# Kernel optimization log

Measured on AMD Instinct MI355X. Metric: run time of the kernel, lower is better.

Reference implementation:

```python
"""Hybrid interleaved decoder trunk: DEPTH pre-RMSNorm residual layers whose token mixer
cycles (layer i uses mixer i mod 3) retention -> chunked causal gMLP -> forgetting attention,
each followed by a dense SwiGLU FFN. All mixers are causal.

Inputs: x (BATCH, SEQ, D_MODEL) float32, positions (BATCH, SEQ) int32, and per-mixer
parameter stacks whose leading axis counts the layers that use that mixer.
Output: (BATCH, SEQ, D_MODEL).
"""
import jax
import jax.numpy as jnp
from jax import lax

D_MODEL = 2048
BATCH = 2
SEQ = 4096
DEPTH = 4

N_MIXERS = 3
CHUNK = 128
EPS = 1e-6

RET_HEADS = 8
RET_DK = D_MODEL // RET_HEADS
RET_DV = 2 * D_MODEL // RET_HEADS
RET_IN = 2 * RET_HEADS * RET_DK + 2 * RET_HEADS * RET_DV
ROPE_BASE = 10000.0

GMLP_DFFN = 6 * D_MODEL
GMLP_HALF = GMLP_DFFN // 2
GMLP_GROUPS = 8
GMLP_GW = GMLP_HALF // GMLP_GROUPS

FOX_HEADS = 16
FOX_HD = D_MODEL // FOX_HEADS
FOX_IN = 4 * FOX_HEADS * FOX_HD + FOX_HEADS

FFN_HIDDEN = -(-8 * D_MODEL // (3 * 256)) * 256

N_RET = (DEPTH + N_MIXERS - 1) // N_MIXERS
N_GMLP = (DEPTH + N_MIXERS - 2) // N_MIXERS
N_FOX = DEPTH // N_MIXERS


def rms_norm(x, g):
    xf = x.astype(jnp.float32)
    y = xf * lax.rsqrt(jnp.mean(xf * xf, axis=-1, keepdims=True) + EPS)
    return (y * g.astype(jnp.float32)).astype(x.dtype)


def standardize(x):
    xf = x.astype(jnp.float32)
    xc = xf - jnp.mean(xf, axis=-1, keepdims=True)
    return xc * lax.rsqrt(jnp.mean(xc * xc, axis=-1, keepdims=True) + EPS)


def rotary(t, positions):
    half = t.shape[-1] // 2
    inv_freq = ROPE_BASE ** (-jnp.arange(half, dtype=jnp.float32) / half)
    ang = positions.astype(jnp.float32)[:, :, None, None] * inv_freq
    cos, sin = jnp.cos(ang), jnp.sin(ang)
    t1, t2 = t[..., :half], t[..., half:]
    return jnp.concatenate([t1 * cos - t2 * sin, t2 * cos + t1 * sin], axis=-1)


def retention_mixer(h, positions, w_in, gn_g, w_out):
    """Multi-scale retention, chunkwise-recurrent form."""
    f32 = jnp.float32
    B, S, _ = h.shape
    H, dk, dv, C = RET_HEADS, RET_DK, RET_DV, CHUNK
    nc = S // C
    proj = h @ w_in
    q, k, v, g = jnp.split(proj, [H * dk, 2 * H * dk, 2 * H * dk + H * dv], axis=-1)
    q = rotary(q.astype(f32).reshape(B, S, H, dk), positions)
    k = rotary(k.astype(f32).reshape(B, S, H, dk), positions) * (dk ** -0.5)
    v = v.astype(f32).reshape(B, S, H, dv)

    def to_chunks(t):
        return t.reshape(B, nc, C, H, t.shape[-1]).transpose(1, 0, 3, 2, 4)

    log_gamma = jnp.log1p(-jnp.exp2(-5.0 - jnp.arange(H, dtype=f32)))
    idx = jnp.arange(C, dtype=f32)
    dist = idx[:, None] - idx[None, :]
    decay_in = jnp.where(dist >= 0,
                         jnp.exp(jnp.maximum(dist, 0.0)[None] * log_gamma[:, None, None]),
                         0.0)
    q_decay = jnp.exp((idx + 1.0)[None, :] * log_gamma[:, None])[..., None]
    k_decay = jnp.exp((C - 1.0 - idx)[None, :] * log_gamma[:, None])[..., None]
    chunk_decay = jnp.exp(C * log_gamma)[:, None, None]

    def step(state, xs):
        qi, ki, vi = xs
        scores = jnp.einsum('bhnd,bhmd->bhnm', qi, ki) * decay_in
        inner = jnp.einsum('bhnm,bhme->bhne', scores, vi)
        cross = jnp.einsum('bhnd,bhde->bhne', qi, state) * q_decay
        state = state * chunk_decay + jnp.einsum('bhmd,bhme->bhde', ki * k_decay, vi)
        return state, inner + cross

    state0 = jnp.zeros((B, H, dk, dv), f32)
    _, o = lax.scan(step, state0, (to_chunks(q), to_chunks(k), to_chunks(v)))
    o = o.transpose(1, 0, 3, 2, 4).reshape(B, S, H, dv)
    o = standardize(o).reshape(B, S, H * dv) * gn_g.astype(f32)
    y = jax.nn.silu(g.astype(f32)) * o
    return y.astype(h.dtype) @ w_out


def gmlp_mixer(h, w_in, ln_g, ln_b, w_s, b_s, w_out):
    """Spatial gating u * (W_s v + b) with causal 128x128 W_s per channel group, per chunk."""
    f32 = jnp.float32
    B, S, _ = h.shape
    G, gw, C = GMLP_GROUPS, GMLP_GW, CHUNK
    nc = S // C
    z = jax.nn.gelu(h @ w_in, approximate=False)
    u, v = jnp.split(z, 2, axis=-1)
    v = (standardize(v) * ln_g.astype(f32) + ln_b.astype(f32)).astype(h.dtype)
    v = v.reshape(B, nc, C, G, gw)
    w_causal = jnp.tril(w_s)
    mixed = jnp.einsum('gts,bnsgc->bntgc', w_causal, v) + b_s.T[None, None, :, :, None]
    y = u * mixed.reshape(B, S, GMLP_HALF)
    return y @ w_out


def fox_mixer(h, w_in, b_f, qn_g, kn_g, w_out):
    """Forgetting attention: softmax(q.k/sqrt(d) + c_t - c_s), c = cumsum log sigmoid forget gate."""
    f32 = jnp.float32
    B, S, _ = h.shape
    H, hd, C = FOX_HEADS, FOX_HD, CHUNK
    D = H * hd
    nb = S // C
    proj = h @ w_in
    q, k, v, g, f_logit = jnp.split(proj, [D, 2 * D, 3 * D, 4 * D], axis=-1)
    q = rms_norm(q.reshape(B, S, H, hd), qn_g).astype(f32)
    k = rms_norm(k.reshape(B, S, H, hd), kn_g).astype(f32)
    v = v.reshape(B, S, H, hd).astype(f32)
    log_f = jax.nn.log_sigmoid(f_logit.astype(f32) + b_f.astype(f32))
    c = jnp.cumsum(log_f, axis=1)
    scale = hd ** -0.5
    q_blocks = q.reshape(B, nb, C, H, hd).transpose(1, 0, 3, 2, 4)
    c_blocks = c.reshape(B, nb, C, H).transpose(1, 0, 3, 2)
    k_all = k.transpose(0, 2, 1, 3)
    v_all = v.transpose(0, 2, 1, 3)
    c_keys = c.transpose(0, 2, 1)
    key_pos = jnp.arange(S)

    def attend_block(args):
        qi, ci, bi = args
        q_pos = bi * C + jnp.arange(C)
        logits = (jnp.einsum('bhqd,bhkd->bhqk', qi, k_all) * scale
                  + (ci[..., :, None] - c_keys[:, :, None, :]))
        logits = jnp.where(key_pos[None, :] <= q_pos[:, None], logits, -jnp.inf)
        p = jax.nn.softmax(logits, axis=-1)
        return jnp.einsum('bhqk,bhkd->bhqd', p, v_all)

    o = lax.map(attend_block, (q_blocks, c_blocks, jnp.arange(nb)))
    o = o.transpose(1, 0, 3, 2, 4).reshape(B, S, D)
    y = jax.nn.sigmoid(g.astype(f32)) * o
    return y.astype(h.dtype) @ w_out


def swiglu(h, w_gate, w_up, w_down):
    return (jax.nn.silu(h @ w_gate) * (h @ w_up)) @ w_down


def _normal(key, shape, scale):
    return jax.random.normal(key, shape, jnp.float32) * scale


def setup_inputs(seed: int = 0) -> dict:
    key = jax.random.key(seed)
    ks = jax.random.split(key, 24)
    D = D_MODEL
    out_scale = (2.0 * DEPTH) ** -0.5
    return {
        "x": _normal(ks[0], (BATCH, SEQ, D), 1.0),
        "positions": jnp.broadcast_to(jnp.arange(SEQ, dtype=jnp.int32), (BATCH, SEQ)),
        "mix_norm_g": 1.0 + _normal(ks[1], (DEPTH, D), 0.1),
        "ffn_norm_g": 1.0 + _normal(ks[2], (DEPTH, D), 0.1),
        "ret_w_in": _normal(ks[3], (N_RET, D, RET_IN), D ** -0.5),
        "ret_gn_g": 1.0 + _normal(ks[4], (N_RET, RET_HEADS * RET_DV), 0.1),
        "ret_w_out": _normal(ks[5], (N_RET, RET_HEADS * RET_DV, D), (RET_HEADS * RET_DV) ** -0.5 * out_scale),
        "gmlp_w_in": _normal(ks[6], (N_GMLP, D, GMLP_DFFN), D ** -0.5),
        "gmlp_ln_g": 1.0 + _normal(ks[7], (N_GMLP, GMLP_HALF), 0.1),
        "gmlp_ln_b": _normal(ks[8], (N_GMLP, GMLP_HALF), 0.1),
        "gmlp_w_s": _normal(ks[9], (N_GMLP, GMLP_GROUPS, CHUNK, CHUNK), 0.5 * CHUNK ** -0.5),
        "gmlp_b_s": 1.0 + _normal(ks[10], (N_GMLP, GMLP_GROUPS, CHUNK), 0.1),
        "gmlp_w_out": _normal(ks[11], (N_GMLP, GMLP_HALF, D), GMLP_HALF ** -0.5 * out_scale),
        "fox_w_in": _normal(ks[12], (N_FOX, D, FOX_IN), D ** -0.5),
        "fox_b_f": jax.random.uniform(ks[13], (N_FOX, FOX_HEADS), jnp.float32, 1.0, 5.0),
        "fox_qn_g": 1.0 + _normal(ks[14], (N_FOX, FOX_HD), 0.1),
        "fox_kn_g": 1.0 + _normal(ks[15], (N_FOX, FOX_HD), 0.1),
        "fox_w_out": _normal(ks[16], (N_FOX, D, D), D ** -0.5 * out_scale),
        "ffn_w_gate": _normal(ks[17], (DEPTH, D, FFN_HIDDEN), D ** -0.5),
        "ffn_w_up": _normal(ks[18], (DEPTH, D, FFN_HIDDEN), D ** -0.5),
        "ffn_w_down": _normal(ks[19], (DEPTH, FFN_HIDDEN, D), FFN_HIDDEN ** -0.5 * out_scale),
    }


def reference(x, positions, mix_norm_g, ffn_norm_g,
              ret_w_in, ret_gn_g, ret_w_out,
              gmlp_w_in, gmlp_ln_g, gmlp_ln_b, gmlp_w_s, gmlp_b_s, gmlp_w_out,
              fox_w_in, fox_b_f, fox_qn_g, fox_kn_g, fox_w_out,
              ffn_w_gate, ffn_w_up, ffn_w_down):
    for i in range(DEPTH):
        kind, j = i % N_MIXERS, i // N_MIXERS
        h = rms_norm(x, mix_norm_g[i])
        if kind == 0:
            y = retention_mixer(h, positions, ret_w_in[j], ret_gn_g[j], ret_w_out[j])
        elif kind == 1:
            y = gmlp_mixer(h, gmlp_w_in[j], gmlp_ln_g[j], gmlp_ln_b[j],
                           gmlp_w_s[j], gmlp_b_s[j], gmlp_w_out[j])
        else:
            y = fox_mixer(h, fox_w_in[j], fox_b_f[j], fox_qn_g[j], fox_kn_g[j], fox_w_out[j])
        x = x + y
        h = rms_norm(x, ffn_norm_g[i])
        x = x + swiglu(h, ffn_w_gate[i], ffn_w_up[i], ffn_w_down[i])
    return x
```

## Files before the change

kernel.hip:

```cpp
#include <hip/hip_runtime.h>
#include <cstdio>
#include <cstdint>
#include <cmath>
namespace pg8 {
#define PG8_LAS __attribute__((address_space(3)))
typedef unsigned short bf16_t;
typedef short bf16x8 __attribute__((ext_vector_type(8)));
typedef float f32x4 __attribute__((ext_vector_type(4)));
typedef unsigned u32x4 __attribute__((ext_vector_type(4)));
constexpr int BM = 256, BK = 64, HALF = 128, HTB = HALF * BK * 2  , STAGE_BYTES = 8 * HTB, NXCD = 8, WGM = 8;

__host__ __device__ __forceinline__ int lds_byte(int r, int c) { const int st = (r >> 4) * 2 + (c >> 5), rr = r & 15, cc = c & 31, ob = rr * 64 + cc * 2; return st * 1024 + (ob ^ (((ob >> 9) & 1) << 5)); }
__host__ __device__ __forceinline__ void stage_rc(int b, int& R, int& C) { const int st = b / 1024, sb = b % 1024, swz = sb ^ (((sb >> 9) & 1) << 5); R = (st >> 1) * 16 + swz / 64; C = (st & 1) * 32 + (swz % 64) / 2; }
__host__ __device__ __forceinline__ int perm32(int rho) { const int n = rho >> 4, i = rho & 15; return 8 * (i >> 2) + 4 * n + (i & 3); }

struct Unit { int pm, pn; };
struct Gemm { const bf16_t* A; const bf16_t* Bt; int M, N, K; };

struct StaticOrder {
    int nM, nN, nwg, G, c;
    __host__ __device__ void init(int M, int N, int G_, int c_) { nM = M / BM; nN = N / BM; nwg = nM * nN; G = G_; c = c_; }
    __host__ __device__ bool next(int i, Unit& u) const {
        const long L = (long)i * G + c; if (L >= nwg) return false;
        int wgid = (int)L; { const int q = nwg / NXCD, r = nwg % NXCD, xcd = wgid % NXCD, off = wgid / NXCD; wgid = (xcd < r ? xcd * (q + 1) : r * (q + 1) + (xcd - r) * q) + off; }
        const int nig = WGM * nN, gid = wgid / nig, fm = gid * WGM, gsz = (nM - fm) < WGM ? (nM - fm) : WGM;
        u.pm = fm + ((wgid % nig) % gsz); u.pn = (wgid % nig) / gsz; return true;
    }
    __device__ __forceinline__ void a_ready(const Unit&) const {}
    __device__ __forceinline__ void done(const Unit&) const {}
};

__device__ __forceinline__ unsigned cvt_pk_bf16(float lo, float hi) { unsigned r; asm volatile("v_cvt_pk_bf16_f32 %0, %1, %2" : "=v"(r) : "v"(lo), "v"(hi)); return r; }
typedef float f32x2 __attribute__((ext_vector_type(2)));
__device__ __forceinline__ f32x2 gelu_pk(f32x2 v) {
    const f32x2 av = __builtin_elementwise_abs(v), d = av * 0.2316418882f + 1.0f;
    f32x2 t; t.x = __builtin_amdgcn_rcpf(d.x); t.y = __builtin_amdgcn_rcpf(d.y);
    f32x2 q = t * 0.5307027145f + (-0.7265760135f); q = q * t + 0.7107068705f; q = q * t + (-0.142248368f); q = q * t + 0.127414796f; q = q * t;
    const f32x2 s = (v * v) * (-0.72134752044f);
    f32x2 e; e.x = __builtin_amdgcn_exp2f(s.x); e.y = __builtin_amdgcn_exp2f(s.y);
    const f32x2 m = v * (q * e), r = v - m;
    f32x2 o; o.x = v.x < 0.f ? m.x : r.x; o.y = v.y < 0.f ? m.y : r.y; return o;
}

typedef float f32x2v __attribute__((ext_vector_type(2)));
typedef __bf16 bf16x2v __attribute__((ext_vector_type(2)));
__device__ __forceinline__ unsigned cvtpk(float lo, float hi) { f32x2v v = {lo, hi}; bf16x2v b = __builtin_convertvector(v, bf16x2v); return __builtin_bit_cast(unsigned, b); }
__device__ __forceinline__ u32x4 pack8(const f32x4 a, const f32x4 b) { u32x4 w; w.x = cvtpk(a[0], a[1]); w.y = cvtpk(a[2], a[3]); w.z = cvtpk(b[0], b[1]); w.w = cvtpk(b[2], b[3]); return w; }
__device__ __forceinline__ float fast_sigmoid(float x) { return __builtin_amdgcn_rcpf(1.0f + __builtin_amdgcn_exp2f(-1.44269504f * x)); }

struct EpiRes {
    static constexpr bool PERM = true, AFTER_DRAIN = false;
    const float* base; float* out; bf16_t* xb; float* rs; int ldc;
    __device__ __forceinline__ void operator()(const f32x4 (&acc)[2][2][4][2], const Unit& u, int wr, int wc, int fr, int fq) const {
        const int row0 = u.pm * BM + wr * 64 + fr, col0 = u.pn * BM + wc * 32 + 8 * fq;
#pragma unroll
        for (int ai = 0; ai < 2; ++ai)
#pragma unroll
            for (int m = 0; m < 4; ++m) { const int row = row0 + ai * HALF + m * 16; const size_t off = (size_t)row * ldc + col0; float ss = 0.f;
#pragma unroll
                for (int bj = 0; bj < 2; ++bj) { const f32x4 b0 = *(const f32x4*)(base + off + bj * HALF), b1 = *(const f32x4*)(base + off + bj * HALF + 4);
                    const f32x4 x0 = b0 + acc[ai][bj][m][0], x1 = b1 + acc[ai][bj][m][1];
                    *(f32x4*)(out + off + bj * HALF) = x0; *(f32x4*)(out + off + bj * HALF + 4) = x1;
                    *(u32x4*)(xb + off + bj * HALF) = pack8(x0, x1);
                    ss += (x0[0] * x0[0] + x0[1] * x0[1]) + (x0[2] * x0[2] + x0[3] * x0[3]) + (x1[0] * x1[0] + x1[1] * x1[1]) + (x1[2] * x1[2] + x1[3] * x1[3]); }
                ss += __shfl_xor(ss, 16); ss += __shfl_xor(ss, 32);
                if (rs != nullptr && fq == 0) __hip_atomic_fetch_add(rs + row, ss, __ATOMIC_RELAXED, __HIP_MEMORY_SCOPE_AGENT);
                if (m & 1) asm volatile("" ::: "memory"); }
    }
};
__device__ __forceinline__ float row_rstd(const float* rs, int row) { return 1.0f / sqrtf(rs[row] * (1.0f / 2048.0f) + 1e-6f); }
struct RsOrder : StaticOrder {
    const float* rs; PG8_LAS float* tab; mutable float pend; mutable int nready;
    __device__ __forceinline__ void a_ready(const Unit& u) const {
        if (threadIdx.x < 256) { pend = rs[u.pm * BM + threadIdx.x];
            if (nready == 0) tab[threadIdx.x] = 1.0f / sqrtf(pend * (1.0f / 2048.0f) + 1e-6f); }
        ++nready;
    }
    __device__ __forceinline__ void done(const Unit&) const {
        if (threadIdx.x < 256) tab[((nready - 1) & 1) * 256 + threadIdx.x] = 1.0f / sqrtf(pend * (1.0f / 2048.0f) + 1e-6f);
    }
};
struct EpiSwiglu {
    static constexpr bool PERM = true, AFTER_DRAIN = false;
    bf16_t* O; int ldc; const PG8_LAS float* tab; mutable int ui;
    __device__ __forceinline__ void operator()(const f32x4 (&acc)[2][2][4][2], const Unit& u, int wr, int wc, int fr, int fq) const {
        const int row0 = u.pm * BM + wr * 64 + fr, col0 = u.pn * HALF + wc * 32 + 8 * fq;
#pragma unroll
        for (int ai = 0; ai < 2; ++ai)
#pragma unroll
            for (int m = 0; m < 4; ++m) { bf16_t* rowp = O + (size_t)(row0 + ai * HALF + m * 16) * ldc + col0; const float r = tab[(ui & 1) * 256 + wr * 64 + fr + ai * HALF + m * 16];
                f32x4 v0, v1;
#pragma unroll
                for (int j = 0; j < 4; ++j) { const float g0 = acc[ai][0][m][0][j] * r, g1 = acc[ai][0][m][1][j] * r;
                    v0[j] = g0 * fast_sigmoid(g0) * (acc[ai][1][m][0][j] * r); v1[j] = g1 * fast_sigmoid(g1) * (acc[ai][1][m][1][j] * r); }
                *(u32x4*)rowp = pack8(v0, v1); }
        ++ui;
    }
};

struct EpiSwigluProbe {
    static constexpr bool PERM = true, AFTER_DRAIN = false;
    bf16_t* O; int never;
    __device__ __forceinline__ void operator()(const f32x4 (&acc)[2][2][4][2], const Unit& u, int wr, int wc, int fr, int fq) const {
        if (never) {
#pragma unroll
        for (int ai = 0; ai < 2; ++ai)
#pragma unroll
// ... 197 lines not shown
}

#ifndef PG8_SP2
#define PG8_SP2 true
#endif
#ifndef PG8_ALIGN
#define PG8_ALIGN true
#endif
constexpr int NWAVES = 8, NTHR = 512;
#ifndef MK_N_LAUNCHES
#define MK_N_LAUNCHES 1
#endif
constexpr int N_PHASES = 25;
constexpr int N_LAUNCHES = MK_N_LAUNCHES;
static_assert(N_LAUNCHES == 1 || N_LAUNCHES == N_PHASES, "MK_N_LAUNCHES is 1 or 25");

constexpr int BATCH = 2, SEQ = 4096, DM = 2048, M = BATCH * SEQ, DEPTH = 4;
constexpr int RET_N = 12288, GM_N = 12288, GM_HALF = 6144, FOX_LD = 8208, FOX_N = 8192, FFN_H = 5632, FFN_N2 = 2 * FFN_H;
constexpr float EPS = 1e-6f;
constexpr float LOG2E = 1.4426950408889634f;

constexpr size_t MiB = (size_t)1 << 20;
constexpr size_t WS_CTL = 0, CTL_ZERO_BYTES = 1 * MiB;
constexpr size_t WS_W_RET_IN = 1 * MiB, SZ_W_RET_IN = 48 * MiB;
constexpr size_t WS_W_RET_OUT = 97 * MiB, SZ_W_RET_OUT = 16 * MiB;
constexpr size_t WS_W_GM_IN = 129 * MiB, WS_W_GM_OUT = 177 * MiB, WS_W_FOX_IN = 201 * MiB, WS_W_FOX_OUT = 233 * MiB;
constexpr size_t WS_W_GU = 241 * MiB, SZ_W_GU = 44 * MiB;
constexpr size_t WS_W_DN = 417 * MiB, SZ_W_DN = 22 * MiB;
constexpr size_t WS_ROPE_C = 505 * MiB, WS_ROPE_S = 509 * MiB;
constexpr size_t WS_H = 513 * MiB;
constexpr size_t WS_A = 545 * MiB;
constexpr size_t WS_B = 737 * MiB;
constexpr size_t WS_C = 833 * MiB;
constexpr size_t WS_MISC = 897 * MiB, WS_END = 913 * MiB;
constexpr size_t MISC_PART = 0, MISC_RSTAT = 8 * MiB, MISC_LF = 9 * MiB, MISC_RSS = 11 * MiB;
constexpr int CW_BAR = 4096;

constexpr int RING_OFF = 0, RING_BYTES = 131072;
constexpr int LDSCTL_OFF = RING_BYTES, MISC_OFF = LDSCTL_OFF + 320;
constexpr int RSTAB_OFF = LDSCTL_OFF + 1024;
constexpr int LDS_BYTES = 147456;
static_assert(MISC_OFF + 128 <= LDS_BYTES, "LDS map");

#define GAS __attribute__((address_space(1)))
#define LAS __attribute__((address_space(3)))
typedef unsigned short bf16;
typedef unsigned v4u __attribute__((ext_vector_type(4)));
typedef unsigned v2u __attribute__((ext_vector_type(2)));
typedef float f32x4 __attribute__((ext_vector_type(4)));
typedef float f32x2 __attribute__((ext_vector_type(2)));
typedef short bf16x8 __attribute__((ext_vector_type(8)));
typedef short s16x4 __attribute__((ext_vector_type(4)));
typedef GAS unsigned gu32;
typedef LAS unsigned char* ldsp;
#define RLX_AGENT __ATOMIC_RELAXED, __HIP_MEMORY_SCOPE_AGENT
#define LDS_WAIT() asm volatile("s_waitcnt lgkmcnt(0)" ::: "memory")
using pg8::cvtpk;
__device__ __forceinline__ float bflo(unsigned w) { return __uint_as_float(w << 16); }
__device__ __forceinline__ float bfhi(unsigned w) { return __uint_as_float(w & 0xffff0000u); }
#define MFMA16(a, b, c) __builtin_amdgcn_mfma_f32_16x16x32_bf16((a), (b), (c), 0, 0, 0)
__device__ __forceinline__ bf16x8 frag_row(const ldsp tile, int RS, int lane) { return *(const LAS bf16x8*)(tile + (lane & 15) * RS + (lane >> 4) * 16); }
typedef short v4i16_t __attribute__((ext_vector_type(4)));
__device__ __forceinline__ s16x4 vtr(const ldsp p) { return __builtin_bit_cast(s16x4, __builtin_amdgcn_ds_read_tr16_b64_v4i16((LAS v4i16_t*)p)); }
__device__ __forceinline__ bf16x8 frag_tr(const ldsp tile, int RS, int lane) {
    const ldsp a = tile + (8 * (lane >> 4) + ((lane & 15) >> 2)) * RS + 8 * (lane & 3);
    const s16x4 lo = vtr(a), hi = vtr(a + 4 * RS);
    return (bf16x8){lo[0], lo[1], lo[2], lo[3], hi[0], hi[1], hi[2], hi[3]};
}
// ... 85 lines not shown
    const int gw = F.vcu * NWAVES + F.wave, NGW = F.G * NWAVES, lane = F.lane;
    const int nblk = ncols / 32, nitems = (K / 64) * nblk;
    for (int it = gw; it < nitems; it += NGW) {
        const int kb = it / nblk, nb = it % nblk, k0 = 64 * kb, n0 = 32 * nb;
        const int drow0 = ilv == 0 ? n0 : ((n0 >> 7) * 256 + (n0 & 127) + (ilv == 2 ? 128 : 0));
#pragma unroll 8
        for (int i = 0; i < 32; ++i) { const int kk = 2 * i + (lane >> 5); scr[kk * 33 + (lane & 31)] = W[(size_t)(k0 + kk) * ld + n0 + (lane & 31)]; }
        LDS_WAIT(); asm volatile("" ::: "memory");
        const int c = lane & 7;
        f32x4 ga = {1.f, 1.f, 1.f, 1.f}, gb = {1.f, 1.f, 1.f, 1.f};
        if (gvec) { ga = *(const f32x4*)(gvec + k0 + 8 * c); gb = *(const f32x4*)(gvec + k0 + 8 * c + 4); }
#pragma unroll
        for (int j = 0; j < 4; ++j) { const int n = (lane >> 3) + 8 * j; const LAS float* s = scr + (8 * c) * 33 + n;
            v4u o; o.x = cvtpk(s[0 * 33] * ga[0], s[1 * 33] * ga[1]); o.y = cvtpk(s[2 * 33] * ga[2], s[3 * 33] * ga[3]); o.z = cvtpk(s[4 * 33] * gb[0], s[5 * 33] * gb[1]); o.w = cvtpk(s[6 * 33] * gb[2], s[7 * 33] * gb[3]);
            *(GAS v4u*)(WT + (size_t)(drow0 + n) * K + k0 + 8 * c) = o; }
        LDS_WAIT(); asm volatile("" ::: "memory");
    }
}
__device__ __forceinline__ void p0_prologue(Frame& F, const void* const* in, unsigned char* ws) {
    const float* mixg = (const float*)in[2]; const float* ffng = (const float*)in[3];
    for (int j = 0; j < 2; ++j) {
        transpose_job(F, (const float*)in[4] + (size_t)j * DM * RET_N, DM, RET_N, RET_N, (bf16*)(ws + WS_W_RET_IN + j * SZ_W_RET_IN), 0, mixg + (size_t)(3 * j) * DM);
        transpose_job(F, (const float*)in[6] + (size_t)j * 4096 * DM, 4096, DM, DM, (bf16*)(ws + WS_W_RET_OUT + j * SZ_W_RET_OUT), 0, nullptr);
    }
    transpose_job(F, (const float*)in[7], DM, GM_N, GM_N, (bf16*)(ws + WS_W_GM_IN), 0, mixg + DM);
    transpose_job(F, (const float*)in[12], GM_HALF, DM, DM, (bf16*)(ws + WS_W_GM_OUT), 0, nullptr);
    transpose_job(F, (const float*)in[13], DM, FOX_LD, FOX_N, (bf16*)(ws + WS_W_FOX_IN), 0, mixg + 2 * DM);
    transpose_job(F, (const float*)in[17], DM, DM, DM, (bf16*)(ws + WS_W_FOX_OUT), 0, nullptr);
    for (int i = 0; i < DEPTH; ++i) {
        transpose_job(F, (const float*)in[18] + (size_t)i * DM * FFN_H, DM, FFN_H, FFN_H, (bf16*)(ws + WS_W_GU + i * SZ_W_GU), 1, ffng + (size_t)i * DM);
        transpose_job(F, (const float*)in[19] + (size_t)i * DM * FFN_H, DM, FFN_H, FFN_H, (bf16*)(ws + WS_W_GU + i * SZ_W_GU), 2, ffng + (size_t)i * DM);
        transpose_job(F, (const float*)in[20] + (size_t)i * FFN_H * DM, FFN_H, DM, DM, (bf16*)(ws + WS_W_DN + i * SZ_W_DN), 0, nullptr);
    }
    { const float* x = (const float*)in[0]; bf16* xb = (bf16*)(ws + WS_H); float* rss = (float*)(ws + WS_MISC + MISC_RSS);
      const int gw = F.vcu * NWAVES + F.wave, NGW = F.G * NWAVES, lane = F.lane;
      for (int m = gw; m < M; m += NGW) { const f32x4* xr = (const f32x4*)(x + (size_t)m * DM) + lane; v2u* o8 = (v2u*)(xb + (size_t)m * DM) + lane; float ss = 0.f;
#pragma unroll
          for (int j = 0; j < 8; ++j) { const f32x4 v = xr[64 * j]; ss += (v.x * v.x + v.y * v.y) + (v.z * v.z + v.w * v.w); v2u w; w.x = cvtpk(v.x, v.y); w.y = cvtpk(v.z, v.w); o8[64 * j] = w; }
          ss = wave_sum(ss); if (lane == 0) rss[m] = ss; }
      for (int i = F.vcu * NTHR + F.tid; i < 7 * M; i += F.G * NTHR) rss[M + i] = 0.f; }
    { const int* pos = (const int*)in[1]; float* cs = (float*)(ws + WS_ROPE_C); float* sn = (float*)(ws + WS_ROPE_S);
      const int gid = F.vcu * NTHR + F.tid, i = gid & 127, step = (F.G * NTHR) >> 7;
      const double invf = exp2(-(double)i * (13.287712379549449 / 128.0));
      for (int r = gid >> 7; r < M; r += step) { const double ang = (double)pos[r] * invf; const double rr = ang - 6.283185307179586 * rint(ang * 0.15915494309189535);
          const float a = (float)rr; cs[(size_t)r * 128 + i] = cosf(a); sn[(size_t)r * 128 + i] = sinf(a); } }
}

__device__ __forceinline__ void ret_core_phase(Frame& F, const bf16* q, const bf16* k, const bf16* v, bf16* o) {
    constexpr int RSQ = 272, RSV = 80, RSS = 528;
    const ldsp LQ = F.lds, LK = F.lds + 34816, LV = F.lds + 69632, LV2 = F.lds + 79872, LST = F.lds + 90112;
    const int tid = F.tid, lane = F.lane, w = F.wave, g4 = lane >> 4, l15 = lane & 15;
    for (int unit = F.vcu; unit < 256; unit += F.G) {
        const int bh = unit >> 4, es = unit & 15, h = bh & 7, b = bh >> 3, e0 = es * 32;
        const float lg2 = log1pf(-exp2f(-5.0f - (float)h)) * LOG2E;
        const float cd = exp2f(128.0f * lg2);
        f32x4 st[2][2];
#pragma unroll
        for (int a = 0; a < 2; ++a)
#pragma unroll
            for (int t = 0; t < 2; ++t) st[a][t] = (f32x4){0.f, 0.f, 0.f, 0.f};
        __syncthreads();
        for (int i = tid; i < 16896 / 4; i += NTHR) ((LAS unsigned*)LST)[i] = 0u;
        v4u pq[4], pk[4], pv;
        const size_t rb0 = (size_t)bh * SEQ;
#define RC_LD_QK(cc, dd) do { _Pragma("unroll") for (int ps = 0; ps < 4; ++ps) { const int r_ = ps * 32 + (tid >> 4), c_ = tid & 15; \
            pq[ps] = *(const v4u*)(q + (rb0 + (cc) * 128 + r_) * 256 + (dd) * 128 + c_ * 8); pk[ps] = *(const v4u*)(k + (rb0 + (cc) * 128 + r_) * 256 + (dd) * 128 + c_ * 8); } } while (0)
#define RC_ST_QK() do { _Pragma("unroll") for (int ps = 0; ps < 4; ++ps) { const int r_ = ps * 32 + (tid >> 4), c_ = tid & 15; \
            *(LAS v4u*)(LQ + r_ * RSQ + c_ * 16) = pq[ps]; *(LAS v4u*)(LK + r_ * RSQ + c_ * 16) = pk[ps]; } } while (0)
#define RC_LD_V(cc) do { pv = *(const v4u*)(v + (rb0 + (cc) * 128 + (tid >> 2)) * 512 + e0 + (tid & 3) * 8); } while (0)
        RC_LD_V(0); RC_LD_QK(0, 0);
        for (int ci = 0; ci < 32; ++ci) {
            __syncthreads();
            { const int r = tid >> 2, c = tid & 3; const v4u vv = pv;
// ... 110 lines not shown
            const f32x4 ga = *(const f32x4*)(lng + col0 + c8), gb = *(const f32x4*)(lng + col0 + c8 + 4), ba = *(const f32x4*)(lnb + col0 + c8), bb = *(const f32x4*)(lnb + col0 + c8 + 4);
            v4u o;
            o.x = cvtpk((bflo(vv.x) - rs.x) * rs.y * ga[0] + ba[0], (bfhi(vv.x) - rs.x) * rs.y * ga[1] + ba[1]);
            o.y = cvtpk((bflo(vv.y) - rs.x) * rs.y * ga[2] + ba[2], (bfhi(vv.y) - rs.x) * rs.y * ga[3] + ba[3]);
            o.z = cvtpk((bflo(vv.z) - rs.x) * rs.y * gb[0] + bb[0], (bfhi(vv.z) - rs.x) * rs.y * gb[1] + bb[1]);
            o.w = cvtpk((bflo(vv.w) - rs.x) * rs.y * gb[2] + bb[2], (bfhi(vv.w) - rs.x) * rs.y * gb[3] + bb[3]);
            *(LAS v4u*)(LN + r * RSN + c8 * 2) = o; }
        __syncthreads();
        f32x4 acc[16];
#pragma unroll
        for (int c = 0; c < 16; ++c) acc[c] = (f32x4){0.f, 0.f, 0.f, 0.f};
#pragma unroll
        for (int ks = 0; ks < 4; ++ks) {
            const bf16x8 a = frag_row(LW + (16 * w) * RSW + ks * 64, RSW, lane);
#pragma unroll
            for (int c = 0; c < 16; ++c) acc[c] = MFMA16(a, frag_tr(LN + (32 * ks) * RSN + (16 * c) * 2, RSN, lane), acc[c]);
        }
        __syncthreads();
#pragma unroll
        for (int r = 0; r < 4; ++r) { const int t = 16 * w + 4 * g4 + r; const float bs = bsp[gg * 128 + t];
#pragma unroll
            for (int c = 0; c < 16; ++c) *(LAS unsigned short*)(LN + t * RSN + (16 * c + l15) * 2) = (unsigned short)(cvtpk(acc[c][r] + bs, 0.f) & 0xffffu); }
        __syncthreads();
#pragma unroll
        for (int ps = 0; ps < 8; ++ps) { const int id = ps * NTHR + tid, r = id >> 5, c8 = (id & 31) * 8;
            const v4u mv = *(const LAS v4u*)(LN + r * RSN + c8 * 2); const size_t off = (size_t)(row0 + r) * GM_HALF + col0 + c8; const v4u uv = *(const v4u*)(u + off);
            v4u o; o.x = cvtpk(bflo(uv.x) * bflo(mv.x), bfhi(uv.x) * bfhi(mv.x)); o.y = cvtpk(bflo(uv.y) * bflo(mv.y), bfhi(uv.y) * bfhi(mv.y));
            o.z = cvtpk(bflo(uv.z) * bflo(mv.z), bfhi(uv.z) * bfhi(mv.z)); o.w = cvtpk(bflo(uv.w) * bflo(mv.w), bfhi(uv.w) * bfhi(mv.w));
            *(v4u*)(y + off) = o; }
    }
}

__device__ __forceinline__ void fox_prep_phase(Frame& F, const bf16* qk  , bf16* qkn, const float* qg, const float* kg,
                                               const float* x, const float* rs, const float* gmix, const float* wfox, const float* bfg, float* lf) {
    const int lane = F.lane, gw = F.vcu * NWAVES + F.wave, NGW = F.G * NWAVES;
    for (int idx = F.tid; idx < DM * 4; idx += NTHR) { const int k = idx >> 2, qd = idx & 3; const f32x4 w = *(const f32x4*)(wfox + (size_t)k * FOX_LD + FOX_N + 4 * qd) * gmix[k];
        const int slot = ((k >> 8) * 4 + (k & 3)) * 64 + ((k >> 2) & 63);
        *(LAS f32x4*)(F.lds + qd * 32768 + slot * 16) = w; }
    __syncthreads();
    for (int m = gw; m < M; m += NGW) {
        const f32x4* xr = (const f32x4*)(x + (size_t)m * DM) + lane;
        f32x4 v[8];
#pragma unroll
        for (int j = 0; j < 8; ++j) v[j] = xr[64 * j];
        f32x4 a[4];
#pragma unroll
        for (int qd = 0; qd < 4; ++qd) a[qd] = (f32x4){0.f, 0.f, 0.f, 0.f};
#pragma unroll
        for (int j = 0; j < 8; ++j)
#pragma unroll
            for (int e = 0; e < 4; ++e) { const float hv = v[j][e];
#pragma unroll
                for (int qd = 0; qd < 4; ++qd) a[qd] += hv * *(const LAS f32x4*)(F.lds + qd * 32768 + ((j * 4 + e) * 64 + lane) * 16);
                asm volatile("" ::: "memory"); }
        float z = 0.f;
#pragma unroll
        for (int qd = 0; qd < 4; ++qd)
#pragma unroll
            for (int i = 0; i < 4; ++i) { const float t = wave_sum(a[qd][i]); z = (lane == qd * 4 + i) ? t : z; }
        if (lane < 16) lf[(size_t)m * 16 + lane] = log_sigmoid(z * pg8::row_rstd(rs, m) + bfg[lane]);
    }
    for (int it = gw; it < 2 * M; it += NGW) {
        const int isk = it >= M; const size_t base = (size_t)it * DM; const float* gp = isk ? kg : qg; const float sc = isk ? 1.0f : 0.08838834764831845f * LOG2E;
#pragma unroll
        for (int j = 0; j < 4; ++j) { const int e0 = 8 * (lane + 64 * j); const v4u xv = *(const v4u*)(qk + base + e0);
            float x8[8] = {bflo(xv.x), bfhi(xv.x), bflo(xv.y), bfhi(xv.y), bflo(xv.z), bfhi(xv.z), bflo(xv.w), bfhi(xv.w)};
            float ss = 0.f;
#pragma unroll
            for (int e = 0; e < 8; ++e) ss += x8[e] * x8[e];
            ss += __shfl_xor(ss, 1); ss += __shfl_xor(ss, 2); ss += __shfl_xor(ss, 4); ss += __shfl_xor(ss, 8);
            const float rstd = sc / sqrtf(ss * (1.0f / 128.0f) + EPS);
            const f32x4 g0 = *(const f32x4*)(gp + (e0 & 127)), g1 = *(const f32x4*)(gp + (e0 & 127) + 4);
            v4u w; w.x = cvtpk(x8[0] * rstd * g0[0], x8[1] * rstd * g0[1]); w.y = cvtpk(x8[2] * rstd * g0[2], x8[3] * rstd * g0[3]);
            w.z = cvtpk(x8[4] * rstd * g1[0], x8[5] * rstd * g1[1]); w.w = cvtpk(x8[6] * rstd * g1[2], x8[7] * rstd * g1[3]);
            *(v4u*)(qkn + base + e0) = w; }
    }
}
// ... 100 lines not shown
                    v2u o; o.x = cvtpk(O[dt][4 * g + 0] * il * bflo(gv.x), O[dt][4 * g + 1] * il * bfhi(gv.x)); o.y = cvtpk(O[dt][4 * g + 2] * il * bflo(gv.y), O[dt][4 * g + 3] * il * bfhi(gv.y));
                    *(v2u*)(y + yoff + dt * 32 + 8 * g) = o; }
        }
    }
#undef FA_LOAD
#undef FA_STORE
}
#ifndef R_RET_CORE
#define R_RET_CORE 1
#endif
#ifndef R_RET_GN
#define R_RET_GN 1
#endif
#ifndef R_GM_SP
#define R_GM_SP 1
#endif
#ifndef R_FOX_ATTN
#define R_FOX_ATTN 1
#endif
#ifndef R_FOX_PREP
#define R_FOX_PREP 1
#endif
#ifndef R_PRO
#define R_PRO 1
#endif

struct Args { const void* in[21]; float* out; unsigned char* ws; int ph_lo, ph_hi, li, pad; };
#define IN(k) (lo <= (k) && (k) < hi)
#define SEAM(k) do { if (N_LAUNCHES == 1 && IN(k) && IN((k) + 1)) xcd_barrier(bar); } while (0)
template <int L>
__device__ __forceinline__ void layer_body(Frame& F, const Args& args, const XcdBarrier& bar, const int lo, const int hi) {
    unsigned char* ws = args.ws;
    constexpr int kind = L % 3, j = L / 3, pb = 1 + 6 * L;
    const float* xsrc = (L == 0) ? (const float*)args.in[0] : args.out;
    float* xo = args.out;
    bf16* XB = (bf16*)(ws + WS_H);
    bf16* A0 = (bf16*)(ws + WS_A); bf16* B0 = (bf16*)(ws + WS_B); bf16* C0 = (bf16*)(ws + WS_C);
    unsigned char* misc = ws + WS_MISC;
    float* rss = (float*)(misc + MISC_RSS);
    PG8_LAS float* rtab = (PG8_LAS float*)(F.lds + RSTAB_OFF);
    if (IN(pb + 0)) {
        if (kind == 0) {
            pg8::Gemm g{XB, (const bf16*)(ws + WS_W_RET_IN + j * SZ_W_RET_IN), M, RET_N, DM}; pg8::RsOrder S; S.init(M, RET_N, F.G, (int)blockIdx.x); S.rs = rss + (size_t)(2 * L) * M; S.tab = rtab; S.pend = 0.f; S.nready = 0;
            pg8::EpiRetIn E{A0, A0 + (size_t)M * 2048, A0 + (size_t)M * 4096, A0 + (size_t)M * 8192, (const float*)(ws + WS_ROPE_C), (const float*)(ws + WS_ROPE_S), rtab, 0};
            pg8::gemm_phase<pg8::EpiRetIn, pg8::RsOrder, PG8_ALIGN, PG8_SP2>(F.lds + RING_OFF, g, S, E);
        } else if (kind == 1) {
            pg8::Gemm g{XB, (const bf16*)(ws + WS_W_GM_IN), M, GM_N, DM}; pg8::RsOrder S; S.init(M, GM_N, F.G, (int)blockIdx.x); S.rs = rss + (size_t)(2 * L) * M; S.tab = rtab; S.pend = 0.f; S.nready = 0;
            pg8::EpiGeluUV E{A0, A0 + (size_t)M * GM_HALF, (pg8::f32x2v*)(misc + MISC_PART), rtab, 0};
            pg8::gemm_phase<pg8::EpiGeluUV, pg8::RsOrder, PG8_ALIGN, PG8_SP2>(F.lds + RING_OFF, g, S, E);
        } else {
            pg8::Gemm g{XB, (const bf16*)(ws + WS_W_FOX_IN), M, FOX_N, DM}; pg8::RsOrder S; S.init(M, FOX_N, F.G, (int)blockIdx.x); S.rs = rss + (size_t)(2 * L) * M; S.tab = rtab; S.pend = 0.f; S.nready = 0;
            pg8::EpiFoxIn E{A0, (size_t)M * 2048, rtab, 0};
            pg8::gemm_phase<pg8::EpiFoxIn, pg8::RsOrder, PG8_ALIGN, PG8_SP2>(F.lds + RING_OFF, g, S, E);
        }
    }
    SEAM(pb + 0);
    if (IN(pb + 1)) {
        if (kind == 0) { for (int rep_ = 0; rep_ < R_RET_CORE; ++rep_) ret_core_phase(F, A0, A0 + (size_t)M * 2048, A0 + (size_t)M * 4096, B0); }
        else if (kind == 1) { gm_stat_phase(F, (const f32x2*)(misc + MISC_PART), (f32x2*)(misc + MISC_RSTAT)); }
        else { for (int rep_ = 0; rep_ < R_FOX_PREP; ++rep_) fox_prep_phase(F, A0, A0 + (size_t)M * 8192, (const float*)args.in[15], (const float*)args.in[16],
                              xsrc, rss + (size_t)(2 * L) * M, (const float*)args.in[2] + (size_t)L * DM, (const float*)args.in[13], (const float*)args.in[14], (float*)(misc + MISC_LF)); }
    }
    SEAM(pb + 1);
    if (IN(pb + 2)) {
        if (kind == 0) { for (int rep_ = 0; rep_ < R_RET_GN; ++rep_) ret_gn_phase(F, B0, A0 + (size_t)M * 8192, (const float*)args.in[5] + (size_t)j * 4096, C0); }
        else if (kind == 1) { for (int rep_ = 0; rep_ < R_GM_SP; ++rep_) gm_spatial_phase(F, A0, A0 + (size_t)M * GM_HALF, (const f32x2*)(misc + MISC_RSTAT), (const float*)args.in[8], (const float*)args.in[9], (const float*)args.in[10], (const float*)args.in[11], B0); }
        else { for (int rep_ = 0; rep_ < R_FOX_ATTN; ++rep_) fox_attn_phase(F, A0 + (size_t)M * 8192, A0 + (size_t)M * 10240, A0 + (size_t)M * 4096, A0 + (size_t)M * 6144, (const float*)(misc + MISC_LF), B0); }
    }
    SEAM(pb + 2);
    if (IN(pb + 3)) {
        const bf16* Ain = kind == 0 ? C0 : B0; constexpr int K = kind == 0 ? 4096 : (kind == 1 ? GM_HALF : DM);
        const bf16* Wt = kind == 0 ? (const bf16*)(ws + WS_W_RET_OUT + j * SZ_W_RET_OUT) : (kind == 1 ? (const bf16*)(ws + WS_W_GM_OUT) : (const bf16*)(ws + WS_W_FOX_OUT));
        pg8::Gemm g{Ain, Wt, M, DM, K}; pg8::StaticOrder S; S.init(M, DM, F.G, (int)blockIdx.x);
        pg8::EpiRes E{xsrc, xo, XB, rss + (size_t)(2 * L + 1) * M, DM};
        pg8::gemm_phase<pg8::EpiRes, pg8::StaticOrder, PG8_ALIGN, PG8_SP2>(F.lds + RING_OFF, g, S, E);
    }
    SEAM(pb + 3);
    if (IN(pb + 4)) {
        pg8::Gemm g{XB, (const bf16*)(ws + WS_W_GU + L * SZ_W_GU), M, FFN_N2, DM}; pg8::RsOrder S; S.init(M, FFN_N2, F.G, (int)blockIdx.x); S.rs = rss + (size_t)(2 * L + 1) * M; S.tab = rtab; S.pend = 0.f; S.nready = 0;
        pg8::EpiSwiglu E{A0, FFN_H, rtab, 0};
        pg8::gemm_phase<pg8::EpiSwiglu, pg8::RsOrder, PG8_ALIGN, PG8_SP2>(F.lds + RING_OFF, g, S, E);
    }
    SEAM(pb + 4);
    if (IN(pb + 5)) {
        pg8::Gemm g{A0, (const bf16*)(ws + WS_W_DN + L * SZ_W_DN), M, DM, FFN_H}; pg8::StaticOrder S; S.init(M, DM, F.G, (int)blockIdx.x);
        pg8::EpiRes E{xo, xo, XB, (L + 1 < DEPTH) ? rss + (size_t)(2 * L + 2) * M : nullptr, DM};
        pg8::gemm_phase<pg8::EpiRes, pg8::StaticOrder, PG8_ALIGN, PG8_SP2>(F.lds + RING_OFF, g, S, E);
    }
    SEAM(pb + 5);
}
__global__ void __launch_bounds__(NWAVES * 64, 2) trunk_fwd(Args args) {
    extern __shared__ __attribute__((aligned(16))) unsigned char lds[];
    Frame F;
    F.lds = (ldsp)lds;
    F.MISC = (volatile LAS unsigned*)(F.lds + MISC_OFF);
    F.tid = threadIdx.x; F.lane = F.tid & 63; F.wave = __builtin_amdgcn_readfirstlane(F.tid >> 6);
    F.G = gridDim.x; { const int bx = blockIdx.x; F.vcu = (F.G % 8 == 0) ? (bx % 8) * (F.G / 8) + bx / 8 : bx; }
    F.ctl = (gu32*)(args.ws + WS_CTL);
    for (int u = F.tid; u < (LDS_BYTES - LDSCTL_OFF) / 4; u += NWAVES * 64) ((LAS unsigned*)(F.lds + LDSCTL_OFF))[u] = 0u;
    __syncthreads();
    XcdBarrier bar; bar.bar = (unsigned*)(F.ctl + CW_BAR); bar.x = 0; bar.st = nullptr;
    if (N_LAUNCHES == 1) bar = xcd_barrier_post((unsigned*)(F.ctl + CW_BAR), F.MISC + 8);
    const int lo = args.ph_lo, hi = args.ph_hi;
    if (IN(0)) for (int rep_ = 0; rep_ < R_PRO; ++rep_) p0_prologue(F, args.in, args.ws);
    SEAM(0);
    layer_body<0>(F, args, bar, lo, hi); layer_body<1>(F, args, bar, lo, hi); layer_body<2>(F, args, bar, lo, hi); layer_body<3>(F, args, bar, lo, hi);
}
#undef IN
#undef SEAM

extern "C" void kernel_launch(void* const* d_in, const int* in_sizes, int n_in, void* d_out, int out_size, void* d_ws, size_t ws_size, hipStream_t stream) {
    static int grid = 0;
    if (grid == 0) {
        if (n_in != 21 || in_sizes[0] != M * DM || out_size != M * DM || ws_size < WS_END) { fprintf(stderr, "kernel_launch: unexpected shapes (n_in %d, in0 %d, out %d, ws %zu); nothing launched\n", n_in, n_in > 0 ? in_sizes[0] : -1, out_size, ws_size); grid = -1; return; }
        int dev = 0, cus = 0, per_cu = 0;
        if (hipGetDevice(&dev) != hipSuccess || hipDeviceGetAttribute(&cus, hipDeviceAttributeMultiprocessorCount, dev) != hipSuccess) { grid = -1; return; }
        if (hipFuncSetAttribute((const void*)trunk_fwd, hipFuncAttributeMaxDynamicSharedMemorySize, LDS_BYTES) != hipSuccess) { fprintf(stderr, "kernel_launch: hipFuncSetAttribute failed\n"); grid = -1; return; }
        if (hipOccupancyMaxActiveBlocksPerMultiprocessor(&per_cu, (const void*)trunk_fwd, NWAVES * 64, LDS_BYTES) != hipSuccess || per_cu < 1)
            fprintf(stderr, "kernel_launch: note: occupancy query reports %d workgroups per CU\n", per_cu);
        (void)hipGetLastError();
// ... 15 lines not shown
```

Before: 5.144 ms.

## Keep residual stream in bf16 and replace row-sumsq atomics with partial slots

The residual epilogues now read the running residual from the bf16 copy and write only bf16, except the first layer, which reads the fp32 input, and the last layer, which writes fp32 output. Per-row sum-of-squares atomics are replaced by plain stores into 32 partial slots per row, which consumers sum when computing the RMS scale. The forgetting-attention prep also reads the bf16 residual. This cuts fp32 residual traffic and atomic contention, but the residual now accumulates in bf16 across layers, which loses precision.

```diff
diff --git a/kernel.hip b/kernel.hip
--- a/kernel.hip
+++ b/kernel.hip
@@ -48,7 +48,7 @@
 __device__ __forceinline__ u32x4 pack8(const f32x4 a, const f32x4 b) { u32x4 w; w.x = cvtpk(a[0], a[1]); w.y = cvtpk(a[2], a[3]); w.z = cvtpk(b[0], b[1]); w.w = cvtpk(b[2], b[3]); return w; }
 __device__ __forceinline__ float fast_sigmoid(float x) { return __builtin_amdgcn_rcpf(1.0f + __builtin_amdgcn_exp2f(-1.44269504f * x)); }
 
-struct EpiRes {
+template <bool BASE_F32, bool OUT_F32> struct EpiRes {
     static constexpr bool PERM = true, AFTER_DRAIN = false;
     const float* base; float* out; bf16_t* xb; float* rs; int ldc;
     __device__ __forceinline__ void operator()(const f32x4 (&acc)[2][2][4][2], const Unit& u, int wr, int wc, int fr, int fq) const {
@@ -58,21 +58,31 @@
 #pragma unroll
             for (int m = 0; m < 4; ++m) { const int row = row0 + ai * HALF + m * 16; const size_t off = (size_t)row * ldc + col0; float ss = 0.f;
 #pragma unroll
-                for (int bj = 0; bj < 2; ++bj) { const f32x4 b0 = *(const f32x4*)(base + off + bj * HALF), b1 = *(const f32x4*)(base + off + bj * HALF + 4);
+                for (int bj = 0; bj < 2; ++bj) { f32x4 b0, b1;
+                    if (BASE_F32) { b0 = *(const f32x4*)(base + off + bj * HALF); b1 = *(const f32x4*)(base + off + bj * HALF + 4); }
+                    else { const u32x4 w = *(const u32x4*)(xb + off + bj * HALF);
+                        b0 = (f32x4){__uint_as_float(w.x << 16), __uint_as_float(w.x & 0xffff0000u), __uint_as_float(w.y << 16), __uint_as_float(w.y & 0xffff0000u)};
+                        b1 = (f32x4){__uint_as_float(w.z << 16), __uint_as_float(w.z & 0xffff0000u), __uint_as_float(w.w << 16), __uint_as_float(w.w & 0xffff0000u)}; }
                     const f32x4 x0 = b0 + acc[ai][bj][m][0], x1 = b1 + acc[ai][bj][m][1];
-                    *(f32x4*)(out + off + bj * HALF) = x0; *(f32x4*)(out + off + bj * HALF + 4) = x1;
-                    *(u32x4*)(xb + off + bj * HALF) = pack8(x0, x1);
+                    if (OUT_F32) { *(f32x4*)(out + off + bj * HALF) = x0; *(f32x4*)(out + off + bj * HALF + 4) = x1; }
+                    else *(u32x4*)(xb + off + bj * HALF) = pack8(x0, x1);
                     ss += (x0[0] * x0[0] + x0[1] * x0[1]) + (x0[2] * x0[2] + x0[3] * x0[3]) + (x1[0] * x1[0] + x1[1] * x1[1]) + (x1[2] * x1[2] + x1[3] * x1[3]); }
-                ss += __shfl_xor(ss, 16); ss += __shfl_xor(ss, 32);
-                if (rs != nullptr && fq == 0) __hip_atomic_fetch_add(rs + row, ss, __ATOMIC_RELAXED, __HIP_MEMORY_SCOPE_AGENT);
+                if (!OUT_F32) { ss += __shfl_xor(ss, 16); ss += __shfl_xor(ss, 32);
+                    if (fq == 0) rs[(size_t)row * 32 + u.pn * 4 + wc] = ss; }
                 if (m & 1) asm volatile("" ::: "memory"); }
     }
 };
-__device__ __forceinline__ float row_rstd(const float* rs, int row) { return 1.0f / sqrtf(rs[row] * (1.0f / 2048.0f) + 1e-6f); }
+__device__ __forceinline__ float row_sumsq(const float* rs, int row) {
+    const f32x4* p = (const f32x4*)(rs + (size_t)row * 32); f32x4 t = p[0];
+#pragma unroll
+    for (int i = 1; i < 8; ++i) t += p[i];
+    return (t[0] + t[1]) + (t[2] + t[3]);
+}
+__device__ __forceinline__ float row_rstd(const float* rs, int row) { return 1.0f / sqrtf(row_sumsq(rs, row) * (1.0f / 2048.0f) + 1e-6f); }
 struct RsOrder : StaticOrder {
     const float* rs; PG8_LAS float* tab; mutable float pend; mutable int nready;
     __device__ __forceinline__ void a_ready(const Unit& u) const {
-        if (threadIdx.x < 256) { pend = rs[u.pm * BM + threadIdx.x];
+        if (threadIdx.x < 256) { pend = row_sumsq(rs, u.pm * BM + threadIdx.x);
             if (nready == 0) tab[threadIdx.x] = 1.0f / sqrtf(pend * (1.0f / 2048.0f) + 1e-6f); }
         ++nready;
     }
@@ -336,8 +346,8 @@
 constexpr size_t WS_A = 545 * MiB;
 constexpr size_t WS_B = 737 * MiB;
 constexpr size_t WS_C = 833 * MiB;
-constexpr size_t WS_MISC = 897 * MiB, WS_END = 913 * MiB;
-constexpr size_t MISC_PART = 0, MISC_RSTAT = 8 * MiB, MISC_LF = 9 * MiB, MISC_RSS = 11 * MiB;
+constexpr size_t WS_MISC = 897 * MiB, WS_RSP = 913 * MiB, WS_END = 921 * MiB;
+constexpr size_t MISC_PART = 0, MISC_RSTAT = 8 * MiB, MISC_LF = 9 * MiB;
 constexpr int CW_BAR = 4096;
 
 constexpr int RING_OFF = 0, RING_BYTES = 131072;
@@ -489,13 +499,12 @@
         transpose_job(F, (const float*)in[19] + (size_t)i * DM * FFN_H, DM, FFN_H, FFN_H, (bf16*)(ws + WS_W_GU + i * SZ_W_GU), 2, ffng + (size_t)i * DM);
         transpose_job(F, (const float*)in[20] + (size_t)i * FFN_H * DM, FFN_H, DM, DM, (bf16*)(ws + WS_W_DN + i * SZ_W_DN), 0, nullptr);
     }
-    { const float* x = (const float*)in[0]; bf16* xb = (bf16*)(ws + WS_H); float* rss = (float*)(ws + WS_MISC + MISC_RSS);
+    { const float* x = (const float*)in[0]; bf16* xb = (bf16*)(ws + WS_H); float* rss = (float*)(ws + WS_RSP);
       const int gw = F.vcu * NWAVES + F.wave, NGW = F.G * NWAVES, lane = F.lane;
       for (int m = gw; m < M; m += NGW) { const f32x4* xr = (const f32x4*)(x + (size_t)m * DM) + lane; v2u* o8 = (v2u*)(xb + (size_t)m * DM) + lane; float ss = 0.f;
 #pragma unroll
           for (int j = 0; j < 8; ++j) { const f32x4 v = xr[64 * j]; ss += (v.x * v.x + v.y * v.y) + (v.z * v.z + v.w * v.w); v2u w; w.x = cvtpk(v.x, v.y); w.y = cvtpk(v.z, v.w); o8[64 * j] = w; }
-          ss = wave_sum(ss); if (lane == 0) rss[m] = ss; }
-      for (int i = F.vcu * NTHR + F.tid; i < 7 * M; i += F.G * NTHR) rss[M + i] = 0.f; }
+          ss = wave_sum(ss); if (lane < 32) rss[(size_t)m * 32 + lane] = lane == 0 ? ss : 0.f; } }
     { const int* pos = (const int*)in[1]; float* cs = (float*)(ws + WS_ROPE_C); float* sn = (float*)(ws + WS_ROPE_S);
       const int gid = F.vcu * NTHR + F.tid, i = gid & 127, step = (F.G * NTHR) >> 7;
       const double invf = exp2(-(double)i * (13.287712379549449 / 128.0));
@@ -672,17 +681,17 @@
 }
 
 __device__ __forceinline__ void fox_prep_phase(Frame& F, const bf16* qk  , bf16* qkn, const float* qg, const float* kg,
-                                               const float* x, const float* rs, const float* gmix, const float* wfox, const float* bfg, float* lf) {
+                                               const bf16* x, const float* rs, const float* gmix, const float* wfox, const float* bfg, float* lf) {
     const int lane = F.lane, gw = F.vcu * NWAVES + F.wave, NGW = F.G * NWAVES;
     for (int idx = F.tid; idx < DM * 4; idx += NTHR) { const int k = idx >> 2, qd = idx & 3; const f32x4 w = *(const f32x4*)(wfox + (size_t)k * FOX_LD + FOX_N + 4 * qd) * gmix[k];
         const int slot = ((k >> 8) * 4 + (k & 3)) * 64 + ((k >> 2) & 63);
         *(LAS f32x4*)(F.lds + qd * 32768 + slot * 16) = w; }
     __syncthreads();
     for (int m = gw; m < M; m += NGW) {
-        const f32x4* xr = (const f32x4*)(x + (size_t)m * DM) + lane;
+        const v2u* xr = (const v2u*)(x + (size_t)m * DM) + lane;
         f32x4 v[8];
 #pragma unroll
-        for (int j = 0; j < 8; ++j) v[j] = xr[64 * j];
+        for (int j = 0; j < 8; ++j) { const v2u t = xr[64 * j]; v[j] = (f32x4){bflo(t.x), bfhi(t.x), bflo(t.y), bfhi(t.y)}; }
         f32x4 a[4];
 #pragma unroll
         for (int qd = 0; qd < 4; ++qd) a[qd] = (f32x4){0.f, 0.f, 0.f, 0.f};
@@ -849,24 +858,23 @@
 __device__ __forceinline__ void layer_body(Frame& F, const Args& args, const XcdBarrier& bar, const int lo, const int hi) {
     unsigned char* ws = args.ws;
     constexpr int kind = L % 3, j = L / 3, pb = 1 + 6 * L;
-    const float* xsrc = (L == 0) ? (const float*)args.in[0] : args.out;
     float* xo = args.out;
     bf16* XB = (bf16*)(ws + WS_H);
     bf16* A0 = (bf16*)(ws + WS_A); bf16* B0 = (bf16*)(ws + WS_B); bf16* C0 = (bf16*)(ws + WS_C);
     unsigned char* misc = ws + WS_MISC;
-    float* rss = (float*)(misc + MISC_RSS);
+    float* rss = (float*)(ws + WS_RSP);
     PG8_LAS float* rtab = (PG8_LAS float*)(F.lds + RSTAB_OFF);
     if (IN(pb + 0)) {
         if (kind == 0) {
-            pg8::Gemm g{XB, (const bf16*)(ws + WS_W_RET_IN + j * SZ_W_RET_IN), M, RET_N, DM}; pg8::RsOrder S; S.init(M, RET_N, F.G, (int)blockIdx.x); S.rs = rss + (size_t)(2 * L) * M; S.tab = rtab; S.pend = 0.f; S.nready = 0;
+            pg8::Gemm g{XB, (const bf16*)(ws + WS_W_RET_IN + j * SZ_W_RET_IN), M, RET_N, DM}; pg8::RsOrder S; S.init(M, RET_N, F.G, (int)blockIdx.x); S.rs = rss + (size_t)(2 * L) * M * 32; S.tab = rtab; S.pend = 0.f; S.nready = 0;
             pg8::EpiRetIn E{A0, A0 + (size_t)M * 2048, A0 + (size_t)M * 4096, A0 + (size_t)M * 8192, (const float*)(ws + WS_ROPE_C), (const float*)(ws + WS_ROPE_S), rtab, 0};
             pg8::gemm_phase<pg8::EpiRetIn, pg8::RsOrder, PG8_ALIGN, PG8_SP2>(F.lds + RING_OFF, g, S, E);
         } else if (kind == 1) {
-            pg8::Gemm g{XB, (const bf16*)(ws + WS_W_GM_IN), M, GM_N, DM}; pg8::RsOrder S; S.init(M, GM_N, F.G, (int)blockIdx.x); S.rs = rss + (size_t)(2 * L) * M; S.tab = rtab; S.pend = 0.f; S.nready = 0;
+            pg8::Gemm g{XB, (const bf16*)(ws + WS_W_GM_IN), M, GM_N, DM}; pg8::RsOrder S; S.init(M, GM_N, F.G, (int)blockIdx.x); S.rs = rss + (size_t)(2 * L) * M * 32; S.tab = rtab; S.pend = 0.f; S.nready = 0;
             pg8::EpiGeluUV E{A0, A0 + (size_t)M * GM_HALF, (pg8::f32x2v*)(misc + MISC_PART), rtab, 0};
             pg8::gemm_phase<pg8::EpiGeluUV, pg8::RsOrder, PG8_ALIGN, PG8_SP2>(F.lds + RING_OFF, g, S, E);
         } else {
-            pg8::Gemm g{XB, (const bf16*)(ws + WS_W_FOX_IN), M, FOX_N, DM}; pg8::RsOrder S; S.init(M, FOX_N, F.G, (int)blockIdx.x); S.rs = rss + (size_t)(2 * L) * M; S.tab = rtab; S.pend = 0.f; S.nready = 0;
+            pg8::Gemm g{XB, (const bf16*)(ws + WS_W_FOX_IN), M, FOX_N, DM}; pg8::RsOrder S; S.init(M, FOX_N, F.G, (int)blockIdx.x); S.rs = rss + (size_t)(2 * L) * M * 32; S.tab = rtab; S.pend = 0.f; S.nready = 0;
             pg8::EpiFoxIn E{A0, (size_t)M * 2048, rtab, 0};
             pg8::gemm_phase<pg8::EpiFoxIn, pg8::RsOrder, PG8_ALIGN, PG8_SP2>(F.lds + RING_OFF, g, S, E);
         }
@@ -876,7 +884,7 @@
         if (kind == 0) { for (int rep_ = 0; rep_ < R_RET_CORE; ++rep_) ret_core_phase(F, A0, A0 + (size_t)M * 2048, A0 + (size_t)M * 4096, B0); }
         else if (kind == 1) { gm_stat_phase(F, (const f32x2*)(misc + MISC_PART), (f32x2*)(misc + MISC_RSTAT)); }
         else { for (int rep_ = 0; rep_ < R_FOX_PREP; ++rep_) fox_prep_phase(F, A0, A0 + (size_t)M * 8192, (const float*)args.in[15], (const float*)args.in[16],
-                              xsrc, rss + (size_t)(2 * L) * M, (const float*)args.in[2] + (size_t)L * DM, (const float*)args.in[13], (const float*)args.in[14], (float*)(misc + MISC_LF)); }
+                              XB, rss + (size_t)(2 * L) * M * 32, (const float*)args.in[2] + (size_t)L * DM, (const float*)args.in[13], (const float*)args.in[14], (float*)(misc + MISC_LF)); }
     }
     SEAM(pb + 1);
     if (IN(pb + 2)) {
@@ -889,20 +897,20 @@
         const bf16* Ain = kind == 0 ? C0 : B0; constexpr int K = kind == 0 ? 4096 : (kind == 1 ? GM_HALF : DM);
         const bf16* Wt = kind == 0 ? (const bf16*)(ws + WS_W_RET_OUT + j * SZ_W_RET_OUT) : (kind == 1 ? (const bf16*)(ws + WS_W_GM_OUT) : (const bf16*)(ws + WS_W_FOX_OUT));
         pg8::Gemm g{Ain, Wt, M, DM, K}; pg8::StaticOrder S; S.init(M, DM, F.G, (int)blockIdx.x);
-        pg8::EpiRes E{xsrc, xo, XB, rss + (size_t)(2 * L + 1) * M, DM};
-        pg8::gemm_phase<pg8::EpiRes, pg8::StaticOrder, PG8_ALIGN, PG8_SP2>(F.lds + RING_OFF, g, S, E);
+        pg8::EpiRes<L == 0, false> E{(const float*)args.in[0], nullptr, XB, rss + (size_t)(2 * L + 1) * M * 32, DM};
+        pg8::gemm_phase<pg8::EpiRes<L == 0, false>, pg8::StaticOrder, PG8_ALIGN, PG8_SP2>(F.lds + RING_OFF, g, S, E);
     }
     SEAM(pb + 3);
     if (IN(pb + 4)) {
-        pg8::Gemm g{XB, (const bf16*)(ws + WS_W_GU + L * SZ_W_GU), M, FFN_N2, DM}; pg8::RsOrder S; S.init(M, FFN_N2, F.G, (int)blockIdx.x); S.rs = rss + (size_t)(2 * L + 1) * M; S.tab = rtab; S.pend = 0.f; S.nready = 0;
+        pg8::Gemm g{XB, (const bf16*)(ws + WS_W_GU + L * SZ_W_GU), M, FFN_N2, DM}; pg8::RsOrder S; S.init(M, FFN_N2, F.G, (int)blockIdx.x); S.rs = rss + (size_t)(2 * L + 1) * M * 32; S.tab = rtab; S.pend = 0.f; S.nready = 0;
         pg8::EpiSwiglu E{A0, FFN_H, rtab, 0};
         pg8::gemm_phase<pg8::EpiSwiglu, pg8::RsOrder, PG8_ALIGN, PG8_SP2>(F.lds + RING_OFF, g, S, E);
     }
     SEAM(pb + 4);
     if (IN(pb + 5)) {
         pg8::Gemm g{A0, (const bf16*)(ws + WS_W_DN + L * SZ_W_DN), M, DM, FFN_H}; pg8::StaticOrder S; S.init(M, DM, F.G, (int)blockIdx.x);
-        pg8::EpiRes E{xo, xo, XB, (L + 1 < DEPTH) ? rss + (size_t)(2 * L + 2) * M : nullptr, DM};
-        pg8::gemm_phase<pg8::EpiRes, pg8::StaticOrder, PG8_ALIGN, PG8_SP2>(F.lds + RING_OFF, g, S, E);
+        pg8::EpiRes<false, L + 1 == DEPTH> E{nullptr, xo, XB, rss + (size_t)((2 * L + 2) & 7) * M * 32, DM};
+        pg8::gemm_phase<pg8::EpiRes<false, L + 1 == DEPTH>, pg8::StaticOrder, PG8_ALIGN, PG8_SP2>(F.lds + RING_OFF, g, S, E);
     }
     SEAM(pb + 5);
 }
```

Result: no change. 5.074 ms (-1.4%).
